# Kernel tuning notes

Hardware: AMD Instinct MI355X
Metric: run time of the kernel (lower is better)

Reference implementation:

```python
"""Hybrid diffusion / flow-matching backbone block over latent tokens (2 layers).

Inputs:
  x      (BATCH, SEQ, D_MODEL)      noisy latent tokens, flattened grid (row = t // GRID_W, col = t % GRID_W)
  c      (BATCH, D_MODEL)           per-sample conditioning vector (adaLN)
  ctx    (BATCH, CTX_LEN, D_MODEL)  context tokens (un-noised prefix through the same layers)
  c_ctx  (D_MODEL,)                 learned constant conditioning vector for context tokens
  + per-layer weights
Output:
  (BATCH, SEQ, D_MODEL) latent stream after the final RMSNorm.

Layer 0: Conformer convolution module || multi-scale pooling mixer (one combined input
projection, channel groups concatenated into one output projection), then squared-ReLU MLP.
Layer 1: grouped-query attention with QK RMSNorm and 2-D axial rotary positions, latent queries
attend to all context keys + all latent keys in one softmax (128-query blocks), then MLP.
"""
import jax, jax.numpy as jnp
from jax import lax

D_MODEL = 2048
BATCH = 1
SEQ = 8192
DEPTH = 2

GRID_W = 64
CTX_LEN = 256
N_MOD = 6
EPS = 1e-6
D_CONV = D_MODEL // 2
CONV_WIDTH = 31
D_POOL = D_MODEL // 2
POOL_WINDOWS = (2, 4, 8, 16)
N_POOL_GROUPS = len(POOL_WINDOWS)
POOL_GROUP = D_POOL // N_POOL_GROUPS
D_IN0 = 2 * D_CONV + D_POOL
HEAD_DIM = 128
N_HEADS = D_MODEL // HEAD_DIM
N_KV_HEADS = 4
GROUP = N_HEADS // N_KV_HEADS
D_Q = N_HEADS * HEAD_DIM
D_KV = N_KV_HEADS * HEAD_DIM
Q_BLOCK = 128
ROPE_AXIS = HEAD_DIM // 2
ROPE_THETA = 10000.0
ATTN_SCALE = HEAD_DIM ** -0.5
D_FF = 4 * D_MODEL


def _rmsnorm(x, g=None):
    xf = x.astype(jnp.float32)
    y = (xf * lax.rsqrt(jnp.mean(xf * xf, axis=-1, keepdims=True) + EPS)).astype(x.dtype)
    return y if g is None else y * g


def _layernorm(x, g, b):
    xf = x.astype(jnp.float32)
    mu = jnp.mean(xf, axis=-1, keepdims=True)
    var = jnp.mean(jnp.square(xf - mu), axis=-1, keepdims=True)
    return ((xf - mu) * lax.rsqrt(var + EPS)).astype(x.dtype) * g + b


def _adaln(cond, w, b):
    return jnp.split(jax.nn.silu(cond) @ w + b, N_MOD, axis=-1)


def _modulate(h, shift, scale):
    return h * (1 + scale) + shift


def _conformer_conv(a, gate, conv_w, conv_b, ln_g, ln_b):
    u = a * jax.nn.sigmoid(gate)
    u = lax.conv_general_dilated(
        u, conv_w[:, None, :], window_strides=(1,),
        padding=((CONV_WIDTH // 2, CONV_WIDTH // 2),),
        dimension_numbers=("NWC", "WIO", "NWC"),
        feature_group_count=D_CONV) + conv_b
    return jax.nn.silu(_layernorm(u, ln_g, ln_b))


def _pool_mixer(u, pool_w, pool_scale):
    b, n, _ = u.shape
    uf = u.astype(jnp.float32)
    cs = jnp.concatenate([jnp.zeros((b, 1, D_POOL), jnp.float32), jnp.cumsum(uf, axis=1)], axis=1)
    t = jnp.arange(n)
    means = []
    for g, w in enumerate(POOL_WINDOWS):
        lo = jnp.maximum(t - w // 2, 0)
        hi = jnp.minimum(t - w // 2 + w, n)
        cs_g = cs[..., g * POOL_GROUP:(g + 1) * POOL_GROUP]
        cnt = (hi - lo).astype(jnp.float32)[None, :, None]
        means.append((jnp.take(cs_g, hi, axis=1) - jnp.take(cs_g, lo, axis=1)) / cnt)
    d = (jnp.concatenate(means, axis=-1) - uf).astype(u.dtype)
    d = d.reshape(b, n, N_POOL_GROUPS, POOL_GROUP)
    y = jnp.einsum("bngc,gcd->bngd", d, pool_w).reshape(b, n, D_POOL)
    return y * pool_scale


def _conv_pool_mixer(h, in_w, conv_w, conv_b, ln_g, ln_b, pool_w, pool_scale, out_w):
    a, gate, u = jnp.split(h @ in_w, [D_CONV, 2 * D_CONV], axis=-1)
    y = jnp.concatenate([_conformer_conv(a, gate, conv_w, conv_b, ln_g, ln_b),
                         _pool_mixer(u, pool_w, pool_scale)], axis=-1)
    return y @ out_w


def _rope_axis(xa, pos):
    half = ROPE_AXIS // 2
    freqs = ROPE_THETA ** (-jnp.arange(half, dtype=jnp.float32) / half)
    ang = pos[:, None] * freqs[None, :]
    cos = jnp.cos(ang)[None, :, None, :]
    sin = jnp.sin(ang)[None, :, None, :]
    x1 = xa[..., :half].astype(jnp.float32)
    x2 = xa[..., half:].astype(jnp.float32)
    return jnp.concatenate([x1 * cos - x2 * sin, x1 * sin + x2 * cos], axis=-1).astype(xa.dtype)


def _rope_2d(x, pos_row, pos_col):
    return jnp.concatenate([_rope_axis(x[..., :ROPE_AXIS], pos_row),
                            _rope_axis(x[..., ROPE_AXIS:], pos_col)], axis=-1)


def _gqa_block(qb, k, v):
    s = jnp.einsum("bkgqd,bksd->bkgqs", qb, k, preferred_element_type=jnp.float32) * ATTN_SCALE
    p = jax.nn.softmax(s, axis=-1).astype(v.dtype)
    return jnp.einsum("bkgqs,bksd->bkgqd", p, v)


def _attention_mixer(h, hc, pos_row, pos_col, qkv_w, q_norm_g, k_norm_g, out_w, with_ctx_out):
    b, n, _ = h.shape
    nc = hc.shape[1]
    q, k, v = jnp.split(h @ qkv_w, [D_Q, D_Q + D_KV], axis=-1)
    q = _rope_2d(_rmsnorm(q.reshape(b, n, N_HEADS, HEAD_DIM), q_norm_g), pos_row, pos_col)
    k = _rope_2d(_rmsnorm(k.reshape(b, n, N_KV_HEADS, HEAD_DIM), k_norm_g), pos_row, pos_col)
    v = v.reshape(b, n, N_KV_HEADS, HEAD_DIM)
    if with_ctx_out:
        qc, kc, vc = jnp.split(hc @ qkv_w, [D_Q, D_Q + D_KV], axis=-1)
    else:
        kc, vc = jnp.split(hc @ qkv_w[:, D_Q:], [D_KV], axis=-1)
    kc = _rmsnorm(kc.reshape(b, nc, N_KV_HEADS, HEAD_DIM), k_norm_g)
    vc = vc.reshape(b, nc, N_KV_HEADS, HEAD_DIM)
    k_all = jnp.concatenate([kc, k], axis=1).transpose(0, 2, 1, 3)
    v_all = jnp.concatenate([vc, v], axis=1).transpose(0, 2, 1, 3)
    nb = n // Q_BLOCK
    qb = q.reshape(b, nb, Q_BLOCK, N_KV_HEADS, GROUP, HEAD_DIM).transpose(1, 0, 3, 4, 2, 5)
    o = lax.map(lambda blk: _gqa_block(blk, k_all, v_all), qb)
    o = o.transpose(1, 0, 4, 2, 3, 5).reshape(b, n, D_Q)
    y = o @ out_w
    if with_ctx_out:
        qc = _rmsnorm(qc.reshape(b, nc, N_KV_HEADS, GROUP, HEAD_DIM), q_norm_g).transpose(0, 2, 3, 1, 4)
        oc = _gqa_block(qc, kc.transpose(0, 2, 1, 3), vc.transpose(0, 2, 1, 3))
        yc = oc.transpose(0, 3, 1, 2, 4).reshape(b, nc, D_Q) @ out_w
        return y, yc
    return y, None


def _sqrelu_mlp(h, w1, w2):
    return jnp.square(jax.nn.relu(h @ w1)) @ w2


def setup_inputs(seed: int = 0) -> dict:
    key = jax.random.key(seed)
    ks = jax.random.split(key, 32)

    def nrm(k, shape, s):
        return jax.random.normal(k, shape, jnp.float32) * s

    return {
        "x": nrm(ks[0], (BATCH, SEQ, D_MODEL), 1.0),
        "c": nrm(ks[1], (BATCH, D_MODEL), 1.0),
        "ctx": nrm(ks[2], (BATCH, CTX_LEN, D_MODEL), 1.0),
        "c_ctx": nrm(ks[3], (D_MODEL,), 1.0),
        "l0_ada_w": nrm(ks[4], (D_MODEL, N_MOD * D_MODEL), 0.5 * D_MODEL ** -0.5),
        "l0_ada_b": nrm(ks[5], (N_MOD * D_MODEL,), 0.02),
        "l0_in_w": nrm(ks[6], (D_MODEL, D_IN0), D_MODEL ** -0.5),
        "l0_conv_w": nrm(ks[7], (CONV_WIDTH, D_CONV), CONV_WIDTH ** -0.5),
        "l0_conv_b": nrm(ks[8], (D_CONV,), 0.02),
        "l0_conv_ln_g": 1.0 + nrm(ks[9], (D_CONV,), 0.05),
        "l0_conv_ln_b": nrm(ks[10], (D_CONV,), 0.02),
        "l0_pool_w": nrm(ks[11], (N_POOL_GROUPS, POOL_GROUP, POOL_GROUP), POOL_GROUP ** -0.5),
        "l0_pool_scale": 1.0 + nrm(ks[12], (D_POOL,), 0.1),
        "l0_out_w": nrm(ks[13], (D_CONV + D_POOL, D_MODEL), (D_CONV + D_POOL) ** -0.5),
        "l0_mlp_w1": nrm(ks[14], (D_MODEL, D_FF), D_MODEL ** -0.5),
        "l0_mlp_w2": nrm(ks[15], (D_FF, D_MODEL), D_FF ** -0.5),
        "l1_ada_w": nrm(ks[16], (D_MODEL, N_MOD * D_MODEL), 0.5 * D_MODEL ** -0.5),
        "l1_ada_b": nrm(ks[17], (N_MOD * D_MODEL,), 0.02),
        "l1_qkv_w": nrm(ks[18], (D_MODEL, D_Q + 2 * D_KV), D_MODEL ** -0.5),
        "l1_q_norm_g": 1.0 + nrm(ks[19], (HEAD_DIM,), 0.05),
        "l1_k_norm_g": 1.0 + nrm(ks[20], (HEAD_DIM,), 0.05),
        "l1_out_w": nrm(ks[21], (D_Q, D_MODEL), D_Q ** -0.5),
        "l1_mlp_w1": nrm(ks[22], (D_MODEL, D_FF), D_MODEL ** -0.5),
        "l1_mlp_w2": nrm(ks[23], (D_FF, D_MODEL), D_FF ** -0.5),
        "final_g": 1.0 + nrm(ks[24], (D_MODEL,), 0.05),
    }


def reference(x, c, ctx, c_ctx,
              l0_ada_w, l0_ada_b, l0_in_w, l0_conv_w, l0_conv_b, l0_conv_ln_g, l0_conv_ln_b,
              l0_pool_w, l0_pool_scale, l0_out_w, l0_mlp_w1, l0_mlp_w2,
              l1_ada_w, l1_ada_b, l1_qkv_w, l1_q_norm_g, l1_k_norm_g, l1_out_w,
              l1_mlp_w1, l1_mlp_w2, final_g):
    n = x.shape[1]
    rows = n // GRID_W
    pos_row = jnp.repeat(jnp.arange(rows), GRID_W).astype(jnp.float32)
    pos_col = jnp.tile(jnp.arange(GRID_W), rows).astype(jnp.float32)

    layers = (
        (l0_ada_w, l0_ada_b,
         (l0_in_w, l0_conv_w, l0_conv_b, l0_conv_ln_g, l0_conv_ln_b, l0_pool_w, l0_pool_scale, l0_out_w),
         l0_mlp_w1, l0_mlp_w2),
        (l1_ada_w, l1_ada_b,
         (l1_qkv_w, l1_q_norm_g, l1_k_norm_g, l1_out_w),
         l1_mlp_w1, l1_mlp_w2),
    )

    for i in range(DEPTH):
        ada_w, ada_b, mix_p, w1, w2 = layers[i]
        last = i == DEPTH - 1
        sh1, sc1, g1, sh2, sc2, g2 = [m[:, None, :] for m in _adaln(c, ada_w, ada_b)]
        csh1, csc1, cg1, csh2, csc2, cg2 = _adaln(c_ctx, ada_w, ada_b)
        h = _modulate(_rmsnorm(x), sh1, sc1)
        hc = _modulate(_rmsnorm(ctx), csh1, csc1)
        if i % 2 == 0:
            y = _conv_pool_mixer(h, *mix_p)
            yc = None if last else _conv_pool_mixer(hc, *mix_p)
        else:
            y, yc = _attention_mixer(h, hc, pos_row, pos_col, *mix_p, with_ctx_out=not last)
        x = x + g1 * y
        x = x + g2 * _sqrelu_mlp(_modulate(_rmsnorm(x), sh2, sc2), w1, w2)
        if not last:
            ctx = ctx + cg1 * yc
            ctx = ctx + cg2 * _sqrelu_mlp(_modulate(_rmsnorm(ctx), csh2, csc2), w1, w2)

    return _rmsnorm(x, final_g)
```

## Files before the change

kernel.hip:

```cpp
#include <hip/hip_runtime.h>
#include <hip/hip_cooperative_groups.h>
#include <hip/hip_bf16.h>
#include <cstdio>
#include <cstdint>
namespace cg = cooperative_groups;

#define LAS __attribute__((address_space(3)))
typedef unsigned short bf16_t;
typedef short bf16x8 __attribute__((ext_vector_type(8)));
typedef short s16x4 __attribute__((ext_vector_type(4)));
typedef float f32x4 __attribute__((ext_vector_type(4)));
typedef float f32x2 __attribute__((ext_vector_type(2)));
typedef float f32x16 __attribute__((ext_vector_type(16)));
typedef unsigned u32x4 __attribute__((ext_vector_type(4)));
typedef unsigned u32x2 __attribute__((ext_vector_type(2)));

constexpr int DM = 2048, SEQ = 8192, CTX = 256, MT = SEQ + CTX  , DFF = 8192, DIN = 3072;
constexpr int NMODV = 6 * DM;
constexpr float EPS = 1e-6f;

constexpr size_t MiB = 1u << 20;
constexpr size_t WS_BAR = 65536, WS_CTL_BYTES = 262144;
constexpr size_t WS_MODS = 1 * MiB;
constexpr size_t WS_WIN0 = 2 * MiB, WS_WOUT0 = 14 * MiB, WS_WUP0 = 22 * MiB, WS_WDN0 = 54 * MiB;
constexpr size_t WS_WQKV1 = 86 * MiB, WS_WOUT1 = 98 * MiB, WS_WUP1 = 106 * MiB, WS_WDN1 = 138 * MiB, WS_WPOOL = 170 * MiB;
constexpr size_t WS_XR = 172 * MiB;
constexpr size_t WS_XN = 238 * MiB;
constexpr size_t WS_R = 272 * MiB;
constexpr size_t WS_GLU = WS_R, WS_U = WS_R + 33 * MiB, WS_YC = WS_R + 66 * MiB, WS_D = WS_R + 99 * MiB;
constexpr size_t WS_Q = WS_R, WS_K = WS_R + 32 * MiB, WS_V = WS_R + 41 * MiB, WS_O = WS_R + 50 * MiB;
constexpr size_t WS_QKVRAW = 404 * MiB;
constexpr size_t WS_END = 504 * MiB;

constexpr int LDS_BYTES = 147456;

__device__ __forceinline__ unsigned cvt_pk_bf16(float lo, float hi) { unsigned r; asm volatile("v_cvt_pk_bf16_f32 %0, %1, %2" : "=v"(r) : "v"(lo), "v"(hi)); return r; }
__device__ __forceinline__ float wave_sum(float v) {
#pragma unroll
    for (int o = 1; o < 64; o <<= 1) v += __shfl_xor(v, o);
    return v;
}
__device__ __forceinline__ float sigmoidf_(float g) { return 1.0f / (1.0f + __expf(-g)); }

namespace pg8 {
constexpr int BM = 256, BK = 64, HALF = 128, HTB = HALF * BK * 2, STAGE_BYTES = 8 * HTB, NXCD = 8, WGM = 8;
__host__ __device__ __forceinline__ int lds_byte(int r, int c) { const int st = (r >> 4) * 2 + (c >> 5), rr = r & 15, cc = c & 31, ob = rr * 64 + cc * 2; return st * 1024 + (ob ^ (((ob >> 9) & 1) << 5)); }
__host__ __device__ __forceinline__ void stage_rc(int b, int& R, int& C) { const int st = b / 1024, sb = b % 1024, swz = sb ^ (((sb >> 9) & 1) << 5); R = (st >> 1) * 16 + swz / 64; C = (st & 1) * 32 + (swz % 64) / 2; }
__host__ __device__ __forceinline__ int perm32(int rho) { const int n = rho >> 4, i = rho & 15; return 8 * (i >> 2) + 4 * n + (i & 3); }

struct Unit { int pm, pn; };
struct Gemm { const bf16_t* A; const bf16_t* Bt; int M, N, K, lda, ldb, a_pn_off; };

struct StaticOrder {
    int nM, nN, nwg, G, c;
    __host__ __device__ void init(int M, int N, int G_, int c_) { nM = M / BM; nN = N / BM; nwg = nM * nN; G = G_; c = c_; }
    __host__ __device__ bool next(int i, Unit& u) const {
        const long L = (long)i * G + c; if (L >= nwg) return false;
        int wgid = (int)L; { const int q = nwg / NXCD, r = nwg % NXCD, xcd = wgid % NXCD, off = wgid / NXCD; wgid = (xcd < r ? xcd * (q + 1) : r * (q + 1) + (xcd - r) * q) + off; }
        const int nig = WGM * nN, gid = wgid / nig, fm = gid * WGM, gsz = (nM - fm) < WGM ? (nM - fm) : WGM;
        u.pm = fm + ((wgid % nig) % gsz); u.pn = (wgid % nig) / gsz; return true;
    }
};

typedef f32x4 Acc[2][2][4][2];

template <int ACT, bool HAS_SCALE> struct EpiBf16 {
    static constexpr bool PERM = true;
    bf16_t* O; int ldc; int col_off; const float* scale;
    __device__ __forceinline__ void operator()(const Acc& acc, const Unit& u, int wr, int wc, int fr, int fq) const {
        const int row0 = u.pm * BM + wr * 64 + fr; const int col0 = u.pn * BM + wc * 32 + 8 * fq;
        f32x4 sv[2][2];
        if constexpr (HAS_SCALE) {
#pragma unroll
        for (int bj = 0; bj < 2; ++bj)
#pragma unroll
            for (int n = 0; n < 2; ++n) sv[bj][n] = *(const f32x4*)(scale + col0 + bj * HALF + 4 * n);
        }
#pragma unroll
        for (int ai = 0; ai < 2; ++ai)
#pragma unroll
            for (int m = 0; m < 4; ++m) { bf16_t* rowp = O + (size_t)(row0 + ai * HALF + m * 16) * ldc + col_off + col0;
#pragma unroll
                for (int bj = 0; bj < 2; ++bj) { f32x4 v0 = acc[ai][bj][m][0], v1 = acc[ai][bj][m][1];
// ... 29 lines not shown
            for (int ai = 0; ai < 2; ++ai)
#pragma unroll
                for (int m = 0; m < 4; ++m) { float* rowp = GLU + (size_t)(row0 + ai * HALF + m * 16) * 1024 + col0;
#pragma unroll
                    for (int n = 0; n < 2; ++n) { const f32x4 a = acc[ai][0][m][n], g = acc[ai][1][m][n]; f32x4 o;
                        o[0] = a[0] * sigmoidf_(g[0]); o[1] = a[1] * sigmoidf_(g[1]); o[2] = a[2] * sigmoidf_(g[2]); o[3] = a[3] * sigmoidf_(g[3]);
                        *(f32x4*)(rowp + n * 16) = o; } }
        } else {
            const int col0 = (u.pn - 8) * BM + wc * 32 + 4 * fq;
#pragma unroll
            for (int ai = 0; ai < 2; ++ai)
#pragma unroll
                for (int m = 0; m < 4; ++m) { float* rowp = U + (size_t)(row0 + ai * HALF + m * 16) * 1024 + col0;
#pragma unroll
                    for (int bj = 0; bj < 2; ++bj)
#pragma unroll
                        for (int n = 0; n < 2; ++n) *(f32x4*)(rowp + bj * HALF + n * 16) = acc[ai][bj][m][n]; }
        }
    }
};
struct EpiRes {
    static constexpr bool PERM = false;
    const float* baseL; const float* baseC; const float* gateL; const float* gateC; float* out;
    __device__ __forceinline__ void operator()(const Acc& acc, const Unit& u, int wr, int wc, int fr, int fq) const {
        const bool isc = u.pm >= 32;
        const int row0 = u.pm * BM + wr * 64 + fr; const int col0 = u.pn * BM + wc * 32 + 4 * fq;
        const float* gate = isc ? gateC : gateL;
        const float* base = isc ? baseC + (size_t)(row0 - SEQ) * DM : baseL + (size_t)row0 * DM;
        f32x4 gv[2][2];
#pragma unroll
        for (int bj = 0; bj < 2; ++bj)
#pragma unroll
            for (int n = 0; n < 2; ++n) gv[bj][n] = *(const f32x4*)(gate + col0 + bj * HALF + n * 16);
#pragma unroll
        for (int ai = 0; ai < 2; ++ai)
#pragma unroll
            for (int m = 0; m < 4; ++m) { const size_t ro = (size_t)(ai * HALF + m * 16) * DM + col0; float* op = out + (size_t)row0 * DM + ro;
#pragma unroll
                for (int bj = 0; bj < 2; ++bj)
#pragma unroll
                    for (int n = 0; n < 2; ++n) { const f32x4 b = *(const f32x4*)(base + ro + bj * HALF + n * 16);
                        *(f32x4*)(op + bj * HALF + n * 16) = b + gv[bj][n] * acc[ai][bj][m][n]; } }
    }
};

template <class Epi, bool ALIGN_EPI, bool SP2>
__device__ __forceinline__ void gemm_phase(LAS unsigned char* lds, const Gemm g, const StaticOrder& S, const Epi& E, const int tid) {
    const int wid = __builtin_amdgcn_readfirstlane(tid >> 6), lane = tid & 63, wr = wid >> 2, wc = wid & 3, fr = lane & 15, fq = lane >> 4;
    const int K = g.K, nt = K / BK;
    unsigned voffA[2], voffB[2];
#pragma unroll
    for (int i = 0; i < 2; ++i) { int R, C; stage_rc(tid * 16 + i * 8192, R, C); const int Rb = Epi::PERM ? ((R & ~31) + perm32(R & 31)) : R;
        voffA[i] = (unsigned)(R * g.lda + C) * 2u; voffB[i] = (unsigned)(Rb * g.ldb + C) * 2u; }
    const size_t kstep = (size_t)(BK * 2);
    const size_t hstepA = (size_t)HALF * g.lda * 2, hstepB = (size_t)HALF * g.ldb * 2;
    const unsigned ldsw = (unsigned)wid * 1024u;
    const int aoff = lds_byte(wr * 64 + fr, fq * 8), boff = lds_byte(wc * 32 + fr, fq * 8);
#define PG8_UA(u_) ((const char*)g.A + ((size_t)(u_).pm * BM * g.lda + (size_t)(u_).pn * g.a_pn_off) * 2)
#define PG8_UB(u_) ((const char*)g.Bt + (size_t)(u_).pn * BM * g.ldb * 2)
#define PG8_SA(b, h) (((b) * 2 + (h)) * HTB)
#define PG8_SB(b, h) ((4 + (b) * 2 + (h)) * HTB)
#define PG8_STAGE(bufoff, gbase, voff) do { _Pragma("unroll") for (int _i = 0; _i < 2; ++_i) \
        __builtin_amdgcn_global_load_lds((const unsigned*)((const char*)(gbase) + (voff)[_i]), (LAS unsigned*)(lds + (bufoff) + ldsw + _i * 8192), 16, 0, 0); } while (0)
#define PG8_LDA(dst, b, h) do { _Pragma("unroll") for (int m = 0; m < 4; ++m) _Pragma("unroll") for (int k = 0; k < 2; ++k) dst[m][k] = *(const LAS bf16x8*)(lds + PG8_SA(b, h) + aoff + m * 2048 + k * 1024); } while (0)
#define PG8_LDB(dst, b, h) do { _Pragma("unroll") for (int n = 0; n < 2; ++n) _Pragma("unroll") for (int k = 0; k < 2; ++k) dst[n][k] = *(const LAS bf16x8*)(lds + PG8_SB(b, h) + boff + n * 2048 + k * 1024); } while (0)
#define PG8_MMA(ai, bj, At, Bt) do { __builtin_amdgcn_s_setprio(1); _Pragma("unroll") for (int m = 0; m < 4; ++m) _Pragma("unroll") for (int n = 0; n < 2; ++n) _Pragma("unroll") for (int k = 0; k < 2; ++k) \
        acc[ai][bj][m][n] = __builtin_amdgcn_mfma_f32_16x16x32_bf16(Bt[n][k], At[m][k], acc[ai][bj][m][n], 0, 0, 0); __builtin_amdgcn_s_setprio(0); } while (0)
#define PG8_WAIT_V(n) asm volatile("s_waitcnt vmcnt(" #n ")" ::: "memory")
#define PG8_WAIT_L(n) asm volatile("s_waitcnt lgkmcnt(" #n ")" ::: "memory")
#define PG8_BAR __builtin_amdgcn_s_barrier()
#define PG8_SCHED __builtin_amdgcn_sched_barrier(0)
    Unit cur, nxt; int ui = 0;
    if (!S.next(0, cur)) return;
    f32x4 acc[2][2][4][2];
#pragma unroll
    for (int a = 0; a < 2; ++a)
#pragma unroll
        for (int b = 0; b < 2; ++b)
#pragma unroll
            for (int m = 0; m < 4; ++m)
#pragma unroll
                for (int n = 0; n < 2; ++n) acc[a][b][m][n] = (f32x4){0.f, 0.f, 0.f, 0.f};
    bf16x8 At[4][2], B0[2][2], B1[2][2];
    const char* cA = PG8_UA(cur); const char* cB = PG8_UB(cur);
    if constexpr (SP2) {
        PG8_STAGE(PG8_SB(0, 0), cB, voffB); PG8_STAGE(PG8_SB(0, 1), cB + hstepB, voffB); PG8_STAGE(PG8_SA(0, 0), cA, voffA); PG8_STAGE(PG8_SA(0, 1), cA + hstepA, voffA);
        if (wr == 1) PG8_BAR;
        PG8_WAIT_V(2); PG8_BAR;
        PG8_STAGE(PG8_SB(1, 0), cB + kstep, voffB); PG8_STAGE(PG8_SA(1, 0), cA + kstep, voffA); PG8_STAGE(PG8_SB(1, 1), cB + hstepB + kstep, voffB);
        PG8_WAIT_V(6); PG8_BAR;
    } else {
        PG8_STAGE(PG8_SB(0, 0), cB, voffB); PG8_STAGE(PG8_SA(0, 0), cA, voffA); PG8_STAGE(PG8_SB(0, 1), cB + hstepB, voffB); PG8_STAGE(PG8_SA(0, 1), cA + hstepA, voffA);
        if (wr == 1) PG8_BAR;
        PG8_WAIT_V(4); PG8_BAR;
        PG8_STAGE(PG8_SB(1, 0), cB + kstep, voffB); PG8_STAGE(PG8_SA(1, 0), cA + kstep, voffA); PG8_STAGE(PG8_SB(1, 1), cB + hstepB + kstep, voffB);
        PG8_WAIT_V(6); PG8_BAR;
    }
    for (;;) {
        const bool has_next = S.next(ui + 1, nxt);
        const char* nA = has_next ? PG8_UA(nxt) : cA; const char* nB = has_next ? PG8_UB(nxt) : cB;
        for (int t = 0; t < nt; t += 2) {
            const bool last = (t == nt - 2);
            const char* a1 = cA + (size_t)(t + 1) * kstep;
            const char* a2 = last ? nA : cA + (size_t)(t + 2) * kstep; const char* b2 = last ? nB : cB + (size_t)(t + 2) * kstep;
            const char* a3 = a2 + kstep; const char* b3 = b2 + kstep;
            if constexpr (SP2) {
            PG8_LDB(B0, 0, 0); PG8_LDB(B1, 0, 1); PG8_SCHED; PG8_LDA(At, 0, 0); PG8_STAGE(PG8_SA(1, 1), a1 + hstepA, voffA);
            PG8_WAIT_V(8); PG8_WAIT_L(0); PG8_BAR; PG8_MMA(0, 0, At, B0); PG8_MMA(0, 1, At, B1); PG8_BAR; PG8_SCHED;
            PG8_LDA(At, 0, 1); PG8_STAGE(PG8_SB(0, 0), b2, voffB); PG8_STAGE(PG8_SB(0, 1), b2 + hstepB, voffB); PG8_STAGE(PG8_SA(0, 0), a2, voffA);
            PG8_WAIT_V(8); PG8_WAIT_L(0); PG8_BAR; PG8_MMA(1, 0, At, B0); PG8_MMA(1, 1, At, B1); PG8_BAR; PG8_SCHED;
            PG8_LDB(B0, 1, 0); PG8_LDB(B1, 1, 1); PG8_SCHED; PG8_LDA(At, 1, 0); PG8_STAGE(PG8_SA(0, 1), a2 + hstepA, voffA);
            PG8_WAIT_V(8); PG8_WAIT_L(0); PG8_BAR; PG8_MMA(0, 0, At, B0); PG8_MMA(0, 1, At, B1); PG8_BAR; PG8_SCHED;
            PG8_LDA(At, 1, 1); PG8_STAGE(PG8_SB(1, 0), b3, voffB); PG8_STAGE(PG8_SB(1, 1), b3 + hstepB, voffB); PG8_STAGE(PG8_SA(1, 0), a3, voffA);
            PG8_WAIT_V(8); PG8_WAIT_L(0); PG8_BAR; PG8_MMA(1, 0, At, B0); PG8_MMA(1, 1, At, B1); PG8_BAR; PG8_SCHED;
            } else {
            PG8_LDB(B0, 0, 0); PG8_SCHED; PG8_LDA(At, 0, 0); PG8_STAGE(PG8_SA(1, 1), a1 + hstepA, voffA);
            PG8_WAIT_L(8); PG8_BAR; PG8_WAIT_L(0); PG8_MMA(0, 0, At, B0); PG8_BAR; PG8_SCHED;
            PG8_LDB(B1, 0, 1); PG8_STAGE(PG8_SB(0, 0), b2, voffB);
            PG8_BAR; PG8_WAIT_L(0); PG8_MMA(0, 1, At, B1); PG8_BAR;
            PG8_LDA(At, 0, 1); PG8_STAGE(PG8_SA(0, 0), a2, voffA);
            PG8_BAR; PG8_WAIT_L(0); PG8_MMA(1, 0, At, B0); PG8_BAR; PG8_SCHED;
            PG8_STAGE(PG8_SB(0, 1), b2 + hstepB, voffB);
            PG8_WAIT_V(6); PG8_BAR; PG8_MMA(1, 1, At, B1); PG8_BAR;
// ... 231 lines not shown
    __syncthreads();
}

__device__ __forceinline__ void transpose_item(const float* W, int K, int N, bf16_t* WT, int glu_perm, LAS float* scr, int item, int lane, const float* colscale = nullptr) {
    const int nblk = N / 32, kb = item / nblk, nb = item % nblk, k0 = 64 * kb, n0 = 32 * nb;
    int r0 = n0;
    if (glu_perm && n0 < 2048) { const int half = n0 >> 10, ch = n0 & 1023; r0 = (ch >> 7) * 256 + half * 128 + (ch & 127); }
    const int lr = lane >> 3, c4 = (lane & 7) * 4;
    f32x4 v[8];
#pragma unroll
    for (int i = 0; i < 8; ++i) v[i] = *(const f32x4*)(W + (size_t)(k0 + lr + 8 * i) * N + n0 + c4);
    const f32x4 csc = colscale ? *(const f32x4*)(colscale + n0 + c4) : (f32x4){1.f, 1.f, 1.f, 1.f};
#pragma unroll
    for (int i = 0; i < 8; ++i) { LAS float* d = scr + (lr + 8 * i) * 33 + c4; const f32x4 w = v[i] * csc; d[0] = w.x; d[1] = w.y; d[2] = w.z; d[3] = w.w; }
    asm volatile("s_waitcnt lgkmcnt(0)" ::: "memory");
    const int c = lane & 7;
#pragma unroll
    for (int j = 0; j < 4; ++j) { const int n = (lane >> 3) + 8 * j; const LAS float* sp = scr + (8 * c) * 33 + n;
        u32x4 o; o.x = cvt_pk_bf16(sp[0 * 33], sp[1 * 33]); o.y = cvt_pk_bf16(sp[2 * 33], sp[3 * 33]); o.z = cvt_pk_bf16(sp[4 * 33], sp[5 * 33]); o.w = cvt_pk_bf16(sp[6 * 33], sp[7 * 33]);
        *(u32x4*)(WT + (size_t)(r0 + n) * K + k0 + 8 * c) = o; }
    asm volatile("s_waitcnt lgkmcnt(0)" ::: "memory");
}

__device__ __forceinline__ void norm_mod_row(const float* xrow, const float* sh, const float* sc, bf16_t* orow, int lane) {
    const f32x4* xr = (const f32x4*)xrow + lane; f32x4 v[8]; float s = 0.f;
#pragma unroll
    for (int j = 0; j < 8; ++j) { v[j] = xr[64 * j]; s += (v[j].x * v[j].x + v[j].y * v[j].y) + (v[j].z * v[j].z + v[j].w * v[j].w); }
    const float rstd = 1.0f / sqrtf(wave_sum(s) * (1.f / DM) + EPS);
    u32x2* o8 = (u32x2*)orow + lane;
#pragma unroll
    for (int j = 0; j < 8; ++j) { const f32x4 a = ((const f32x4*)sc)[lane + 64 * j], b = ((const f32x4*)sh)[lane + 64 * j]; const f32x4 y = v[j] * rstd * (a + 1.0f) + b;
        u32x2 w; w.x = cvt_pk_bf16(y.x, y.y); w.y = cvt_pk_bf16(y.z, y.w); o8[64 * j] = w; }
}

template <int W> __device__ __forceinline__ void pool_chunk(const float* U, bf16_t* Dd, int row0, int seq_lo, int seq_hi, int ch) {
    f32x2 in[W + 7];
#pragma unroll
    for (int i = 0; i < W + 7; ++i) { const int r = row0 - W / 2 + i; const bool ok = (r >= seq_lo) && (r < seq_hi);
        in[i] = ok ? *(const f32x2*)(U + (size_t)r * 1024 + ch) : (f32x2){0.f, 0.f}; }
#pragma unroll
    for (int o = 0; o < 8; ++o) { f32x2 s = {0.f, 0.f};
#pragma unroll
        for (int j = 0; j < W; ++j) s += in[o + j];
        const int t = row0 + o; const int lo = max(t - W / 2, seq_lo), hi = min(t - W / 2 + W, seq_hi); const float inv = 1.0f / (float)(hi - lo);
        const f32x2 d = s * inv - in[o + W / 2];
        *(unsigned*)(Dd + (size_t)t * 1024 + ch) = cvt_pk_bf16(d.x, d.y); }
}

struct Params { const float* in[25]; float* out; unsigned char* ws; };

__global__ void __launch_bounds__(512, 2) fwd_mega(Params p) {
    extern __shared__ __attribute__((aligned(16))) unsigned char lds_raw[];
    cg::grid_group grid = cg::this_grid();
    LAS unsigned char* lds = (LAS unsigned char*)lds_raw;
    const int G = gridDim.x, bx = blockIdx.x;
// ... 41 lines not shown
            if (r < I_OUT) { transpose_item(p.in[13], DM, DM, (bf16_t*)(ws + WS_WOUT0), 0, scr, r, lane); continue; } r -= I_OUT;
            if (r < I_UP) { transpose_item(p.in[14], DM, DFF, (bf16_t*)(ws + WS_WUP0), 0, scr, r, lane); continue; } r -= I_UP;
            if (r < I_DN) { transpose_item(p.in[15], DFF, DM, (bf16_t*)(ws + WS_WDN0), 0, scr, r, lane); continue; } r -= I_DN;
            if (r < I_IN) { transpose_item(p.in[18], DM, DIN, (bf16_t*)(ws + WS_WQKV1), 0, scr, r, lane); continue; } r -= I_IN;
            if (r < I_OUT) { transpose_item(p.in[21], DM, DM, (bf16_t*)(ws + WS_WOUT1), 0, scr, r, lane); continue; } r -= I_OUT;
            if (r < I_UP) { transpose_item(p.in[22], DM, DFF, (bf16_t*)(ws + WS_WUP1), 0, scr, r, lane); continue; } r -= I_UP;
            if (r < I_DN) { transpose_item(p.in[23], DFF, DM, (bf16_t*)(ws + WS_WDN1), 0, scr, r, lane); continue; } r -= I_DN;
            { const int gidx = r / I_PW; transpose_item(p.in[11] + (size_t)gidx * 65536, 256, 256, (bf16_t*)(ws + WS_WPOOL) + (size_t)gidx * 65536, 0, scr, r % I_PW, lane, p.in[12] + gidx * 256); }
        }
    }
    grid.sync();

    {
        PHASE_BEGIN(); DEFP(bf16_t, XN, WS_XN);
        for (int row = gw; row < MT; row += NGW) {
            const bool isc = row >= SEQ;
            norm_mod_row(isc ? p.in[2] + (size_t)(row - SEQ) * DM : p.in[0] + (size_t)row * DM, MOD(0, isc ? 1 : 0, 0), MOD(0, isc ? 1 : 0, 1), XN + (size_t)row * DM, lane);
        }
    }
    GRID_BAR();

    {
        PHASE_BEGIN(); DEFP(bf16_t, XN, WS_XN); DEFP(bf16_t, W_IN0, WS_WIN0); DEFP(float, GLU, WS_GLU); DEFP(float, U, WS_U);
        pg8::Gemm g{XN, W_IN0, MT, DIN, DM, DM, DM, 0}; pg8::StaticOrder S; S.init(MT, DIN, G, bx);
        pg8::EpiGlu E{GLU, U};
        pg8::gemm_phase<pg8::EpiGlu, true, true>(lds, g, S, E, tid);
    }
    GRID_BAR();

    {
        PHASE_BEGIN(); DEFP(float, GLU, WS_GLU); DEFP(float, U, WS_U); DEFP(bf16_t, YC, WS_YC); DEFP(bf16_t, Dd, WS_D);
        const int ch = 2 * tid;
        f32x2 cw[31];
#pragma unroll
        for (int j = 0; j < 31; ++j) cw[j] = *(const f32x2*)(p.in[7] + j * 1024 + ch);
        const f32x2 cb = *(const f32x2*)(p.in[8] + ch), lg = *(const f32x2*)(p.in[9] + ch), lb = *(const f32x2*)(p.in[10] + ch);
        LAS float* red1 = (LAS float*)lds; LAS float* red2 = (LAS float*)(lds + 256);
        for (int chunk = bx; chunk < MT / 8; chunk += G) {
            const int row0 = chunk * 8; const int seq_lo = row0 < SEQ ? 0 : SEQ, seq_hi = row0 < SEQ ? SEQ : MT;
            f32x2 acc[8];
#pragma unroll
            for (int o = 0; o < 8; ++o) acc[o] = cb;
#pragma unroll
            for (int i = 0; i < 38; ++i) { const int r = row0 - 15 + i; const bool ok = (r >= seq_lo) && (r < seq_hi);
                const f32x2 xv = ok ? *(const f32x2*)(GLU + (size_t)r * 1024 + ch) : (f32x2){0.f, 0.f};
#pragma unroll
                for (int o = 0; o < 8; ++o) { const int j = i - o; if (j >= 0 && j < 31) acc[o] += xv * cw[j]; } }
            float s[8];
#pragma unroll
// ... 10 lines not shown
            if (lane == 0) {
#pragma unroll
                for (int o = 0; o < 8; ++o) red2[wave * 8 + o] = s[o]; }
            __syncthreads();
#pragma unroll
            for (int o = 0; o < 8; ++o) { float t = 0.f;
#pragma unroll
                for (int w = 0; w < 8; ++w) t += red2[w * 8 + o];
                const float rstd = 1.0f / sqrtf(t * (1.f / 1024.f) + EPS);
                const f32x2 y = acc[o] * rstd * lg + lb;
                const float y0 = y.x * sigmoidf_(y.x), y1 = y.y * sigmoidf_(y.y);
                *(unsigned*)(YC + (size_t)(row0 + o) * DM + ch) = cvt_pk_bf16(y0, y1); }
            const int pg = wave >> 1;
            if (pg == 0) pool_chunk<2>(U, Dd, row0, seq_lo, seq_hi, ch);
            else if (pg == 1) pool_chunk<4>(U, Dd, row0, seq_lo, seq_hi, ch);
            else if (pg == 2) pool_chunk<8>(U, Dd, row0, seq_lo, seq_hi, ch);
            else pool_chunk<16>(U, Dd, row0, seq_lo, seq_hi, ch);
        }
    }
    GRID_BAR();

    {
        PHASE_BEGIN(); DEFP(bf16_t, Dd, WS_D); DEFP(bf16_t, W_POOL, WS_WPOOL); DEFP(bf16_t, YC, WS_YC);
        pg8::Gemm g{Dd, W_POOL, MT, 1024, 256, 1024, 256, 256}; pg8::StaticOrder S; S.init(MT, 1024, G, bx);
        pg8::EpiBf16<0, false> E{YC, DM, 1024, nullptr};
        pg8::gemm_phase<pg8::EpiBf16<0, false>, true, true>(lds, g, S, E, tid);
    }
    GRID_BAR();

    {
        PHASE_BEGIN(); DEFP(bf16_t, YC, WS_YC); DEFP(bf16_t, W_OUT0, WS_WOUT0); DEFP(float, XR, WS_XR);
        pg8::Gemm g{YC, W_OUT0, MT, DM, DM, DM, DM, 0}; pg8::StaticOrder S; S.init(MT, DM, G, bx);
        pg8::EpiRes E{p.in[0], p.in[2], MOD(0, 0, 2), MOD(0, 1, 2), XR};
        pg8::gemm_phase<pg8::EpiRes, true, true>(lds, g, S, E, tid);
    }
    GRID_BAR();

    {
        PHASE_BEGIN(); DEFP(bf16_t, XN, WS_XN); DEFP(float, XR, WS_XR);
        for (int row = gw; row < MT; row += NGW) {
            const int cnd = row >= SEQ ? 1 : 0;
            norm_mod_row(XR + (size_t)row * DM, MOD(0, cnd, 3), MOD(0, cnd, 4), XN + (size_t)row * DM, lane);
        }
    }
    GRID_BAR();

    {
        PHASE_BEGIN(); DEFP(bf16_t, XN, WS_XN); DEFP(bf16_t, W_UP0, WS_WUP0); DEFP(bf16_t, H, WS_R);
        pg8::Gemm g{XN, W_UP0, MT, DFF, DM, DM, DM, 0}; pg8::StaticOrder S; S.init(MT, DFF, G, bx);
        pg8::EpiBf16<1, false> E{H, DFF, 0, nullptr};
        pg8::gemm_phase<pg8::EpiBf16<1, false>, true, true>(lds, g, S, E, tid);
    }
    GRID_BAR();

    {
        PHASE_BEGIN(); DEFP(bf16_t, H, WS_R); DEFP(bf16_t, W_DN0, WS_WDN0); DEFP(float, XR, WS_XR);
        pg8::Gemm g{H, W_DN0, MT, DM, DFF, DFF, DFF, 0}; pg8::StaticOrder S; S.init(MT, DM, G, bx);
        pg8::EpiRes E{XR, XR + (size_t)SEQ * DM, MOD(0, 0, 5), MOD(0, 1, 5), XR};
        pg8::gemm_phase<pg8::EpiRes, true, true>(lds, g, S, E, tid);
    }
    GRID_BAR();

    {
        PHASE_BEGIN(); DEFP(bf16_t, XN, WS_XN); DEFP(float, XR, WS_XR);
        for (int row = gw; row < MT; row += NGW) {
            const int cnd = row >= SEQ ? 1 : 0;
            norm_mod_row(XR + (size_t)row * DM, MOD(1, cnd, 0), MOD(1, cnd, 1), XN + (size_t)row * DM, lane);
        }
    }
    GRID_BAR();

    {
        PHASE_BEGIN(); DEFP(bf16_t, XN, WS_XN); DEFP(bf16_t, W_QKV1, WS_WQKV1); DEFP(float, QKVRAW, WS_QKVRAW);
        pg8::Gemm g{XN, W_QKV1, MT, DIN, DM, DM, DM, 0}; pg8::StaticOrder S; S.init(MT, DIN, G, bx);
        pg8::EpiF32 E{QKVRAW, DIN};
        pg8::gemm_phase<pg8::EpiF32, true, true>(lds, g, S, E, tid);
    }
    GRID_BAR();

    {
        PHASE_BEGIN(); DEFP(float, QKVRAW, WS_QKVRAW); DEFP(bf16_t, Qb, WS_Q); DEFP(bf16_t, Kb, WS_K); DEFP(bf16_t, Vb, WS_V);
        const int l31 = lane & 31, hsel = lane >> 5, d0 = 4 * l31, axis = l31 >> 4; const bool second = (l31 & 8) != 0;
        float freq[4];
#pragma unroll
        for (int c = 0; c < 4; ++c) freq[c] = exp2f(-(float)(((d0 & 31) + c)) * (13.287712379549449f / 32.0f));
        const f32x4 qg = *(const f32x4*)(p.in[19] + d0), kg = *(const f32x4*)(p.in[20] + d0);
        for (int row = gw; row < MT; row += NGW) {
            const bool isc = row >= SEQ; const f32x4* src = (const f32x4*)(QKVRAW + (size_t)row * DIN) + lane;
            f32x4 v[12];
#pragma unroll
            for (int j = 0; j < 12; ++j) v[j] = src[64 * j];
            f32x4 cs = {1.f, 1.f, 1.f, 1.f}, sn = {0.f, 0.f, 0.f, 0.f};
            if (!isc) { const float pos = (float)(axis == 0 ? (row >> 6) : (row & 63));
#pragma unroll
                for (int c = 0; c < 4; ++c) { const float ang = pos * freq[c]; cs[c] = cosf(ang); sn[c] = sinf(ang); } }
            const int krow = isc ? row - SEQ : CTX + row;
#pragma unroll
            for (int j = 0; j < 10; ++j) {
                if (j < 8 && isc) continue;
// ... 8 lines not shown
                if (j < 8) *(u32x2*)(Qb + (size_t)row * DM + (2 * j + hsel) * 128 + d0) = w;
                else *(u32x2*)(Kb + (size_t)krow * 512 + (2 * (j - 8) + hsel) * 128 + d0) = w;
            }
#pragma unroll
            for (int j = 10; j < 12; ++j) { u32x2 w; w.x = cvt_pk_bf16(v[j].x, v[j].y); w.y = cvt_pk_bf16(v[j].z, v[j].w);
                *(u32x2*)(Vb + (size_t)krow * 512 + (2 * (j - 10) + hsel) * 128 + d0) = w; }
        }
    }
    GRID_BAR();

    {
        PHASE_BEGIN(); DEFP(bf16_t, Qb, WS_Q); DEFP(bf16_t, Kb, WS_K); DEFP(bf16_t, Vb, WS_V); DEFP(bf16_t, Ob, WS_O);
        const int vcu = (G % 8 == 0) ? (bx % 8) * (G / 8) + bx / 8 : bx;
        for (int uidx = vcu; uidx < 16 * 32; uidx += G) {
            const int h = uidx >> 5, qb = uidx & 31, kvh = h >> 2;
            att::attn_dense_body((const att::bf16*)Qb + (size_t)qb * 256 * DM + h * 128, (const att::bf16*)Kb + kvh * 128, (const att::bf16*)Vb + kvh * 128,
                                 (att::bf16*)Ob + (size_t)qb * 256 * DM + h * 128, MT, (char*)lds_raw, tid);
        }
    }
    GRID_BAR();

    {
        PHASE_BEGIN(); DEFP(bf16_t, Ob, WS_O); DEFP(bf16_t, W_OUT1, WS_WOUT1); DEFP(float, XR, WS_XR);
        pg8::Gemm g{Ob, W_OUT1, SEQ, DM, DM, DM, DM, 0}; pg8::StaticOrder S; S.init(SEQ, DM, G, bx);
        pg8::EpiRes E{XR, XR, MOD(1, 0, 2), MOD(1, 0, 2), XR};
        pg8::gemm_phase<pg8::EpiRes, true, true>(lds, g, S, E, tid);
    }
    GRID_BAR();

    {
        PHASE_BEGIN(); DEFP(bf16_t, XN, WS_XN); DEFP(float, XR, WS_XR);
        for (int row = gw; row < SEQ; row += NGW) norm_mod_row(XR + (size_t)row * DM, MOD(1, 0, 3), MOD(1, 0, 4), XN + (size_t)row * DM, lane);
    }
    GRID_BAR();

    {
        PHASE_BEGIN(); DEFP(bf16_t, XN, WS_XN); DEFP(bf16_t, W_UP1, WS_WUP1); DEFP(bf16_t, H, WS_R);
        pg8::Gemm g{XN, W_UP1, SEQ, DFF, DM, DM, DM, 0}; pg8::StaticOrder S; S.init(SEQ, DFF, G, bx);
        pg8::EpiBf16<1, false> E{H, DFF, 0, nullptr};
        pg8::gemm_phase<pg8::EpiBf16<1, false>, true, true>(lds, g, S, E, tid);
    }
    GRID_BAR();

    {
        PHASE_BEGIN(); DEFP(bf16_t, H, WS_R); DEFP(bf16_t, W_DN1, WS_WDN1); DEFP(float, XR, WS_XR);
        pg8::Gemm g{H, W_DN1, SEQ, DM, DFF, DFF, DFF, 0}; pg8::StaticOrder S; S.init(SEQ, DM, G, bx);
        pg8::EpiRes E{XR, XR, MOD(1, 0, 5), MOD(1, 0, 5), XR};
        pg8::gemm_phase<pg8::EpiRes, true, true>(lds, g, S, E, tid);
    }
    GRID_BAR();

    {
        PHASE_BEGIN(); DEFP(float, XR, WS_XR);
        for (int row = gw; row < SEQ; row += NGW) {
            const f32x4* xr = (const f32x4*)(XR + (size_t)row * DM) + lane; f32x4 v[8]; float s = 0.f;
#pragma unroll
            for (int j = 0; j < 8; ++j) { v[j] = xr[64 * j]; s += (v[j].x * v[j].x + v[j].y * v[j].y) + (v[j].z * v[j].z + v[j].w * v[j].w); }
            const float rstd = 1.0f / sqrtf(wave_sum(s) * (1.f / DM) + EPS);
            f32x4* o = (f32x4*)(p.out + (size_t)row * DM) + lane;
#pragma unroll
            for (int j = 0; j < 8; ++j) o[64 * j] = v[j] * rstd * ((const f32x4*)p.in[24])[lane + 64 * j];
        }
    }
#undef MOD
#undef GRID_BAR
}

extern "C" void kernel_launch(void* const* d_in, const int* in_sizes, int n_in, void* d_out, int out_size, void* d_ws, size_t ws_size, hipStream_t stream) {
    static int grid = 0;
    if (grid == 0) {
        if (n_in != 25 || ws_size < WS_END) { fprintf(stderr, "kernel_launch: n_in %d ws %zu (need 25, >= %zu)\n", n_in, ws_size, (size_t)WS_END); }
// ... 18 lines not shown
```

Measured before the change: 2.451 ms.

## Split-K the context row-tile of layer-0 out and down GEMMs to fill idle CUs

The layer-0 output-projection and MLP down-projection GEMMs over MT=8448 rows have 33 row tiles, so the one context row-tile is a tail wave of 8 tiles. That tile is now scheduled as split-K work (8 and 16 slices) that write fp32 partials to a scratch buffer. The following norm phase reduces the partials, applies the gated residual for the context rows and writes XR before normalising. This adds partial-buffer traffic and a small reduction in exchange for better load balance across the grid. The scheduler becomes a template parameter with per-unit k-offset and tile count.

Result: faster. 2.380 ms (-2.9%).

```diff
diff --git a/kernel.hip b/kernel.hip
--- a/kernel.hip
+++ b/kernel.hip
@@ -30,7 +30,9 @@
 constexpr size_t WS_GLU = WS_R, WS_U = WS_R + 33 * MiB, WS_YC = WS_R + 66 * MiB, WS_D = WS_R + 99 * MiB;
 constexpr size_t WS_Q = WS_R, WS_K = WS_R + 32 * MiB, WS_V = WS_R + 41 * MiB, WS_O = WS_R + 50 * MiB;
 constexpr size_t WS_QKVRAW = 404 * MiB;
+constexpr size_t WS_PART = WS_QKVRAW;
 constexpr size_t WS_END = 504 * MiB;
+constexpr int S_OUT0 = 8, S_DN0 = 16;
 
 constexpr int LDS_BYTES = 147456;
 
@@ -48,17 +50,31 @@
 __host__ __device__ __forceinline__ void stage_rc(int b, int& R, int& C) { const int st = b / 1024, sb = b % 1024, swz = sb ^ (((sb >> 9) & 1) << 5); R = (st >> 1) * 16 + swz / 64; C = (st & 1) * 32 + (swz % 64) / 2; }
 __host__ __device__ __forceinline__ int perm32(int rho) { const int n = rho >> 4, i = rho & 15; return 8 * (i >> 2) + 4 * n + (i & 3); }
 
-struct Unit { int pm, pn; };
+struct Unit { int pm, pn, koff, nt, sub; };
 struct Gemm { const bf16_t* A; const bf16_t* Bt; int M, N, K, lda, ldb, a_pn_off; };
 
 struct StaticOrder {
-    int nM, nN, nwg, G, c;
-    __host__ __device__ void init(int M, int N, int G_, int c_) { nM = M / BM; nN = N / BM; nwg = nM * nN; G = G_; c = c_; }
-    __host__ __device__ bool next(int i, Unit& u) const {
-        const long L = (long)i * G + c; if (L >= nwg) return false;
-        int wgid = (int)L; { const int q = nwg / NXCD, r = nwg % NXCD, xcd = wgid % NXCD, off = wgid / NXCD; wgid = (xcd < r ? xcd * (q + 1) : r * (q + 1) + (xcd - r) * q) + off; }
+    int nM, nN, nwg, G, c, ntFull;
+    __host__ __device__ void init(int M, int N, int K, int G_, int c_) { nM = M / BM; nN = N / BM; nwg = nM * nN; G = G_; c = c_; ntFull = K / BK; }
+    __device__ __forceinline__ void tile(int L, int& pm, int& pn) const {
+        int wgid = L; { const int q = nwg / NXCD, r = nwg % NXCD, xcd = wgid % NXCD, off = wgid / NXCD; wgid = (xcd < r ? xcd * (q + 1) : r * (q + 1) + (xcd - r) * q) + off; }
         const int nig = WGM * nN, gid = wgid / nig, fm = gid * WGM, gsz = (nM - fm) < WGM ? (nM - fm) : WGM;
-        u.pm = fm + ((wgid % nig) % gsz); u.pn = (wgid % nig) / gsz; return true;
+        pm = fm + ((wgid % nig) % gsz); pn = (wgid % nig) / gsz;
+    }
+    __device__ __forceinline__ bool next(int i, Unit& u) const {
+        const int L = i * G + c; const bool ok = L < nwg; int pm, pn; tile(ok ? L : 0, pm, pn);
+        u.pm = pm; u.pn = pn; u.koff = 0; u.nt = ntFull; u.sub = -1; return ok;
+    }
+};
+struct SplitOrder {
+    StaticOrder main; int nMine, pmSub, S, ntSub, nSub;
+    __host__ __device__ void init(int M, int N, int K, int G_, int c_, int pmSub_, int S_) { main.init(M, N, K, G_, c_); nMine = c_ < main.nwg ? (main.nwg - c_ + G_ - 1) / G_ : 0; pmSub = pmSub_; S = S_; ntSub = K / BK / S_; nSub = (N / BM) * S_; }
+    __device__ __forceinline__ bool next(int i, Unit& u) const {
+        const bool ismain = i < nMine;
+        int pm, pn; main.tile(ismain ? i * main.G + main.c : 0, pm, pn);
+        const int j = (i - nMine) * main.G + main.c; const int sl = j % S;
+        u.pm = ismain ? pm : pmSub; u.pn = ismain ? pn : j / S; u.koff = ismain ? 0 : sl * ntSub * BK; u.nt = ismain ? main.ntFull : ntSub; u.sub = ismain ? -1 : sl;
+        return ismain || j < nSub;
     }
 };
 
@@ -134,7 +150,20 @@
 struct EpiRes {
     static constexpr bool PERM = false;
     const float* baseL; const float* baseC; const float* gateL; const float* gateC; float* out;
+    float* part;
     __device__ __forceinline__ void operator()(const Acc& acc, const Unit& u, int wr, int wc, int fr, int fq) const {
+        if (u.sub >= 0) {
+            float* pp = part + ((size_t)u.sub * BM + wr * 64 + fr) * DM + u.pn * BM + wc * 32 + 4 * fq;
+#pragma unroll
+            for (int ai = 0; ai < 2; ++ai)
+#pragma unroll
+                for (int m = 0; m < 4; ++m)
+#pragma unroll
+                    for (int bj = 0; bj < 2; ++bj)
+#pragma unroll
+                        for (int n = 0; n < 2; ++n) *(f32x4*)(pp + (size_t)(ai * HALF + m * 16) * DM + bj * HALF + n * 16) = acc[ai][bj][m][n];
+            return;
+        }
         const bool isc = u.pm >= 32;
         const int row0 = u.pm * BM + wr * 64 + fr; const int col0 = u.pn * BM + wc * 32 + 4 * fq;
         const float* gate = isc ? gateC : gateL;
@@ -156,10 +185,9 @@
     }
 };
 
-template <class Epi, bool ALIGN_EPI, bool SP2>
-__device__ __forceinline__ void gemm_phase(LAS unsigned char* lds, const Gemm g, const StaticOrder& S, const Epi& E, const int tid) {
+template <class Epi, class Sched, bool ALIGN_EPI, bool SP2>
+__device__ __forceinline__ void gemm_phase(LAS unsigned char* lds, const Gemm g, const Sched& S, const Epi& E, const int tid) {
     const int wid = __builtin_amdgcn_readfirstlane(tid >> 6), lane = tid & 63, wr = wid >> 2, wc = wid & 3, fr = lane & 15, fq = lane >> 4;
-    const int K = g.K, nt = K / BK;
     unsigned voffA[2], voffB[2];
 #pragma unroll
     for (int i = 0; i < 2; ++i) { int R, C; stage_rc(tid * 16 + i * 8192, R, C); const int Rb = Epi::PERM ? ((R & ~31) + perm32(R & 31)) : R;
@@ -168,8 +196,8 @@
     const size_t hstepA = (size_t)HALF * g.lda * 2, hstepB = (size_t)HALF * g.ldb * 2;
     const unsigned ldsw = (unsigned)wid * 1024u;
     const int aoff = lds_byte(wr * 64 + fr, fq * 8), boff = lds_byte(wc * 32 + fr, fq * 8);
-#define PG8_UA(u_) ((const char*)g.A + ((size_t)(u_).pm * BM * g.lda + (size_t)(u_).pn * g.a_pn_off) * 2)
-#define PG8_UB(u_) ((const char*)g.Bt + (size_t)(u_).pn * BM * g.ldb * 2)
+#define PG8_UA(u_) ((const char*)g.A + ((size_t)(u_).pm * BM * g.lda + (size_t)(u_).pn * g.a_pn_off + (u_).koff) * 2)
+#define PG8_UB(u_) ((const char*)g.Bt + ((size_t)(u_).pn * BM * g.ldb + (u_).koff) * 2)
 #define PG8_SA(b, h) (((b) * 2 + (h)) * HTB)
 #define PG8_SB(b, h) ((4 + (b) * 2 + (h)) * HTB)
 #define PG8_STAGE(bufoff, gbase, voff) do { _Pragma("unroll") for (int _i = 0; _i < 2; ++_i) \
@@ -211,6 +239,7 @@
     for (;;) {
         const bool has_next = S.next(ui + 1, nxt);
         const char* nA = has_next ? PG8_UA(nxt) : cA; const char* nB = has_next ? PG8_UB(nxt) : cB;
+        const int nt = cur.nt;
         for (int t = 0; t < nt; t += 2) {
             const bool last = (t == nt - 2);
             const char* a1 = cA + (size_t)(t + 1) * kstep;
@@ -488,15 +517,32 @@
     asm volatile("s_waitcnt lgkmcnt(0)" ::: "memory");
 }
 
-__device__ __forceinline__ void norm_mod_row(const float* xrow, const float* sh, const float* sc, bf16_t* orow, int lane) {
-    const f32x4* xr = (const f32x4*)xrow + lane; f32x4 v[8]; float s = 0.f;
-#pragma unroll
-    for (int j = 0; j < 8; ++j) { v[j] = xr[64 * j]; s += (v[j].x * v[j].x + v[j].y * v[j].y) + (v[j].z * v[j].z + v[j].w * v[j].w); }
+__device__ __forceinline__ void norm_finish(const f32x4 (&v)[8], const float* sh, const float* sc, bf16_t* orow, int lane) {
+    float s = 0.f;
+#pragma unroll
+    for (int j = 0; j < 8; ++j) s += (v[j].x * v[j].x + v[j].y * v[j].y) + (v[j].z * v[j].z + v[j].w * v[j].w);
     const float rstd = 1.0f / sqrtf(wave_sum(s) * (1.f / DM) + EPS);
     u32x2* o8 = (u32x2*)orow + lane;
 #pragma unroll
     for (int j = 0; j < 8; ++j) { const f32x4 a = ((const f32x4*)sc)[lane + 64 * j], b = ((const f32x4*)sh)[lane + 64 * j]; const f32x4 y = v[j] * rstd * (a + 1.0f) + b;
         u32x2 w; w.x = cvt_pk_bf16(y.x, y.y); w.y = cvt_pk_bf16(y.z, y.w); o8[64 * j] = w; }
+}
+__device__ __forceinline__ void norm_mod_row(const float* xrow, const float* sh, const float* sc, bf16_t* orow, int lane) {
+    const f32x4* xr = (const f32x4*)xrow + lane; f32x4 v[8];
+#pragma unroll
+    for (int j = 0; j < 8; ++j) v[j] = xr[64 * j];
+    norm_finish(v, sh, sc, orow, lane);
+}
+__device__ __forceinline__ void norm_mod_row_parts(const float* base, const float* gate, const float* part, int S, float* xout, const float* sh, const float* sc, bf16_t* orow, int lane) {
+    f32x4 v[8], a[8];
+#pragma unroll
+    for (int j = 0; j < 8; ++j) { v[j] = ((const f32x4*)base)[lane + 64 * j]; a[j] = (f32x4){0.f, 0.f, 0.f, 0.f}; }
+    for (int sl = 0; sl < S; ++sl) { const f32x4* pp = (const f32x4*)(part + (size_t)sl * 256 * DM) + lane;
+#pragma unroll
+        for (int j = 0; j < 8; ++j) a[j] += pp[64 * j]; }
+#pragma unroll
+    for (int j = 0; j < 8; ++j) { v[j] += ((const f32x4*)gate)[lane + 64 * j] * a[j]; ((f32x4*)xout)[lane + 64 * j] = v[j]; }
+    norm_finish(v, sh, sc, orow, lane);
 }
 
 template <int W> __device__ __forceinline__ void pool_chunk(const float* U, bf16_t* Dd, int row0, int seq_lo, int seq_hi, int ch) {
@@ -584,9 +630,9 @@
 
     {
         PHASE_BEGIN(); DEFP(bf16_t, XN, WS_XN); DEFP(bf16_t, W_IN0, WS_WIN0); DEFP(float, GLU, WS_GLU); DEFP(float, U, WS_U);
-        pg8::Gemm g{XN, W_IN0, MT, DIN, DM, DM, DM, 0}; pg8::StaticOrder S; S.init(MT, DIN, G, bx);
+        pg8::Gemm g{XN, W_IN0, MT, DIN, DM, DM, DM, 0}; pg8::StaticOrder S; S.init(MT, DIN, DM, G, bx);
         pg8::EpiGlu E{GLU, U};
-        pg8::gemm_phase<pg8::EpiGlu, true, true>(lds, g, S, E, tid);
+        pg8::gemm_phase<pg8::EpiGlu, pg8::StaticOrder, true, true>(lds, g, S, E, tid);
     }
     GRID_BAR();
 
@@ -643,59 +689,61 @@
 
     {
         PHASE_BEGIN(); DEFP(bf16_t, Dd, WS_D); DEFP(bf16_t, W_POOL, WS_WPOOL); DEFP(bf16_t, YC, WS_YC);
-        pg8::Gemm g{Dd, W_POOL, MT, 1024, 256, 1024, 256, 256}; pg8::StaticOrder S; S.init(MT, 1024, G, bx);
+        pg8::Gemm g{Dd, W_POOL, MT, 1024, 256, 1024, 256, 256}; pg8::StaticOrder S; S.init(MT, 1024, 256, G, bx);
         pg8::EpiBf16<0, false> E{YC, DM, 1024, nullptr};
-        pg8::gemm_phase<pg8::EpiBf16<0, false>, true, true>(lds, g, S, E, tid);
-    }
-    GRID_BAR();
-
-    {
-        PHASE_BEGIN(); DEFP(bf16_t, YC, WS_YC); DEFP(bf16_t, W_OUT0, WS_WOUT0); DEFP(float, XR, WS_XR);
-        pg8::Gemm g{YC, W_OUT0, MT, DM, DM, DM, DM, 0}; pg8::StaticOrder S; S.init(MT, DM, G, bx);
-        pg8::EpiRes E{p.in[0], p.in[2], MOD(0, 0, 2), MOD(0, 1, 2), XR};
-        pg8::gemm_phase<pg8::EpiRes, true, true>(lds, g, S, E, tid);
-    }
-    GRID_BAR();
-
-    {
-        PHASE_BEGIN(); DEFP(bf16_t, XN, WS_XN); DEFP(float, XR, WS_XR);
-        for (int row = gw; row < MT; row += NGW) {
-            const int cnd = row >= SEQ ? 1 : 0;
-            norm_mod_row(XR + (size_t)row * DM, MOD(0, cnd, 3), MOD(0, cnd, 4), XN + (size_t)row * DM, lane);
+        pg8::gemm_phase<pg8::EpiBf16<0, false>, pg8::StaticOrder, true, true>(lds, g, S, E, tid);
+    }
+    GRID_BAR();
+
+    {
+        PHASE_BEGIN(); DEFP(bf16_t, YC, WS_YC); DEFP(bf16_t, W_OUT0, WS_WOUT0); DEFP(float, XR, WS_XR); DEFP(float, PART, WS_PART);
+        pg8::Gemm g{YC, W_OUT0, MT, DM, DM, DM, DM, 0}; pg8::SplitOrder S; S.init(SEQ, DM, DM, G, bx, 32, S_OUT0);
+        pg8::EpiRes E{p.in[0], p.in[2], MOD(0, 0, 2), MOD(0, 1, 2), XR, PART};
+        pg8::gemm_phase<pg8::EpiRes, pg8::SplitOrder, true, true>(lds, g, S, E, tid);
+    }
+    GRID_BAR();
+
+    {
+        PHASE_BEGIN(); DEFP(bf16_t, XN, WS_XN); DEFP(float, XR, WS_XR); DEFP(float, PART, WS_PART);
+        for (int r = gw; r < MT; r += NGW) {
+            if (r < CTX) { const int row = SEQ + r;
+                norm_mod_row_parts(p.in[2] + (size_t)r * DM, MOD(0, 1, 2), PART + (size_t)r * DM, S_OUT0, XR + (size_t)row * DM, MOD(0, 1, 3), MOD(0, 1, 4), XN + (size_t)row * DM, lane);
+            } else { const int row = r - CTX; norm_mod_row(XR + (size_t)row * DM, MOD(0, 0, 3), MOD(0, 0, 4), XN + (size_t)row * DM, lane); }
         }
     }
     GRID_BAR();
 
     {
         PHASE_BEGIN(); DEFP(bf16_t, XN, WS_XN); DEFP(bf16_t, W_UP0, WS_WUP0); DEFP(bf16_t, H, WS_R);
-        pg8::Gemm g{XN, W_UP0, MT, DFF, DM, DM, DM, 0}; pg8::StaticOrder S; S.init(MT, DFF, G, bx);
+        pg8::Gemm g{XN, W_UP0, MT, DFF, DM, DM, DM, 0}; pg8::StaticOrder S; S.init(MT, DFF, DM, G, bx);
         pg8::EpiBf16<1, false> E{H, DFF, 0, nullptr};
-        pg8::gemm_phase<pg8::EpiBf16<1, false>, true, true>(lds, g, S, E, tid);
-    }
-    GRID_BAR();
-
-    {
-        PHASE_BEGIN(); DEFP(bf16_t, H, WS_R); DEFP(bf16_t, W_DN0, WS_WDN0); DEFP(float, XR, WS_XR);
-        pg8::Gemm g{H, W_DN0, MT, DM, DFF, DFF, DFF, 0}; pg8::StaticOrder S; S.init(MT, DM, G, bx);
-        pg8::EpiRes E{XR, XR + (size_t)SEQ * DM, MOD(0, 0, 5), MOD(0, 1, 5), XR};
-        pg8::gemm_phase<pg8::EpiRes, true, true>(lds, g, S, E, tid);
-    }
-    GRID_BAR();
-
-    {
-        PHASE_BEGIN(); DEFP(bf16_t, XN, WS_XN); DEFP(float, XR, WS_XR);
-        for (int row = gw; row < MT; row += NGW) {
-            const int cnd = row >= SEQ ? 1 : 0;
-            norm_mod_row(XR + (size_t)row * DM, MOD(1, cnd, 0), MOD(1, cnd, 1), XN + (size_t)row * DM, lane);
+        pg8::gemm_phase<pg8::EpiBf16<1, false>, pg8::StaticOrder, true, true>(lds, g, S, E, tid);
+    }
+    GRID_BAR();
+
+    {
+        PHASE_BEGIN(); DEFP(bf16_t, H, WS_R); DEFP(bf16_t, W_DN0, WS_WDN0); DEFP(float, XR, WS_XR); DEFP(float, PART, WS_PART);
+        pg8::Gemm g{H, W_DN0, MT, DM, DFF, DFF, DFF, 0}; pg8::SplitOrder S; S.init(SEQ, DM, DFF, G, bx, 32, S_DN0);
+        pg8::EpiRes E{XR, XR + (size_t)SEQ * DM, MOD(0, 0, 5), MOD(0, 1, 5), XR, PART};
+        pg8::gemm_phase<pg8::EpiRes, pg8::SplitOrder, true, true>(lds, g, S, E, tid);
+    }
+    GRID_BAR();
+
+    {
+        PHASE_BEGIN(); DEFP(bf16_t, XN, WS_XN); DEFP(float, XR, WS_XR); DEFP(float, PART, WS_PART);
+        for (int r = gw; r < MT; r += NGW) {
+            if (r < CTX) { const int row = SEQ + r;
+                norm_mod_row_parts(XR + (size_t)row * DM, MOD(0, 1, 5), PART + (size_t)r * DM, S_DN0, XR + (size_t)row * DM, MOD(1, 1, 0), MOD(1, 1, 1), XN + (size_t)row * DM, lane);
+            } else { const int row = r - CTX; norm_mod_row(XR + (size_t)row * DM, MOD(1, 0, 0), MOD(1, 0, 1), XN + (size_t)row * DM, lane); }
         }
     }
     GRID_BAR();
 
     {
         PHASE_BEGIN(); DEFP(bf16_t, XN, WS_XN); DEFP(bf16_t, W_QKV1, WS_WQKV1); DEFP(float, QKVRAW, WS_QKVRAW);
-        pg8::Gemm g{XN, W_QKV1, MT, DIN, DM, DM, DM, 0}; pg8::StaticOrder S; S.init(MT, DIN, G, bx);
+        pg8::Gemm g{XN, W_QKV1, MT, DIN, DM, DM, DM, 0}; pg8::StaticOrder S; S.init(MT, DIN, DM, G, bx);
         pg8::EpiF32 E{QKVRAW, DIN};
-        pg8::gemm_phase<pg8::EpiF32, true, true>(lds, g, S, E, tid);
+        pg8::gemm_phase<pg8::EpiF32, pg8::StaticOrder, true, true>(lds, g, S, E, tid);
     }
     GRID_BAR();
 
@@ -750,9 +798,9 @@
 
     {
         PHASE_BEGIN(); DEFP(bf16_t, Ob, WS_O); DEFP(bf16_t, W_OUT1, WS_WOUT1); DEFP(float, XR, WS_XR);
-        pg8::Gemm g{Ob, W_OUT1, SEQ, DM, DM, DM, DM, 0}; pg8::StaticOrder S; S.init(SEQ, DM, G, bx);
-        pg8::EpiRes E{XR, XR, MOD(1, 0, 2), MOD(1, 0, 2), XR};
-        pg8::gemm_phase<pg8::EpiRes, true, true>(lds, g, S, E, tid);
+        pg8::Gemm g{Ob, W_OUT1, SEQ, DM, DM, DM, DM, 0}; pg8::StaticOrder S; S.init(SEQ, DM, DM, G, bx);
+        pg8::EpiRes E{XR, XR, MOD(1, 0, 2), MOD(1, 0, 2), XR, nullptr};
+        pg8::gemm_phase<pg8::EpiRes, pg8::StaticOrder, true, true>(lds, g, S, E, tid);
     }
     GRID_BAR();
 
@@ -764,17 +812,17 @@
 
     {
         PHASE_BEGIN(); DEFP(bf16_t, XN, WS_XN); DEFP(bf16_t, W_UP1, WS_WUP1); DEFP(bf16_t, H, WS_R);
-        pg8::Gemm g{XN, W_UP1, SEQ, DFF, DM, DM, DM, 0}; pg8::StaticOrder S; S.init(SEQ, DFF, G, bx);
+        pg8::Gemm g{XN, W_UP1, SEQ, DFF, DM, DM, DM, 0}; pg8::StaticOrder S; S.init(SEQ, DFF, DM, G, bx);
         pg8::EpiBf16<1, false> E{H, DFF, 0, nullptr};
-        pg8::gemm_phase<pg8::EpiBf16<1, false>, true, true>(lds, g, S, E, tid);
+        pg8::gemm_phase<pg8::EpiBf16<1, false>, pg8::StaticOrder, true, true>(lds, g, S, E, tid);
     }
     GRID_BAR();
 
     {
         PHASE_BEGIN(); DEFP(bf16_t, H, WS_R); DEFP(bf16_t, W_DN1, WS_WDN1); DEFP(float, XR, WS_XR);
-        pg8::Gemm g{H, W_DN1, SEQ, DM, DFF, DFF, DFF, 0}; pg8::StaticOrder S; S.init(SEQ, DM, G, bx);
-        pg8::EpiRes E{XR, XR, MOD(1, 0, 5), MOD(1, 0, 5), XR};
-        pg8::gemm_phase<pg8::EpiRes, true, true>(lds, g, S, E, tid);
+        pg8::Gemm g{H, W_DN1, SEQ, DM, DFF, DFF, DFF, 0}; pg8::StaticOrder S; S.init(SEQ, DM, DFF, G, bx);
+        pg8::EpiRes E{XR, XR, MOD(1, 0, 5), MOD(1, 0, 5), XR, nullptr};
+        pg8::gemm_phase<pg8::EpiRes, pg8::StaticOrder, true, true>(lds, g, S, E, tid);
     }
     GRID_BAR();
 
```
